# Kernel tuning notes

Hardware: AMD Instinct MI355X
Metric: run time of the kernel (lower is better)

The kernel has to match this reference:

```python
"""Hybrid decoder layer: macaron half-step SwiGLU FFNs around a Hymba-style parallel-head-group token mixer.

The mixer splits its width between two head groups that read the same normalised input:
  A) LongNet-style dilated sliding-window softmax attention (NoPE, causal), mixing the
     dilation configs (128,1), (512,4), (2048,16) weighted by their softmax denominators;
  B) gated DeltaNet (Qwen3-Next style): short causal conv on q/k/v, L2-normalised q/k,
     per-head decay and beta, chunked delta rule, gated RMSNorm on the output.
Inputs: x (BATCH, SEQ, D_MODEL) float32 plus parameters. Output: (BATCH, SEQ, D_MODEL).
"""
import math
import jax, jax.numpy as jnp
from jax import lax
import numpy as np

D_MODEL = 4096
BATCH = 4
SEQ = 2048
DEPTH = 1

D_FF = 11008
ATTN_HEAD_DIM = 128
N_ATTN_HEADS = D_MODEL // (2 * ATTN_HEAD_DIM)
D_ATTN = N_ATTN_HEADS * ATTN_HEAD_DIM
DILATED_CONFIGS = ((128, 1), (512, 4), (2048, 16))
ATTN_BLOCK = 128
DN_HEAD_DIM = 128
N_DN_HEADS = D_MODEL // (2 * DN_HEAD_DIM)
D_DN = N_DN_HEADS * DN_HEAD_DIM
CONV_WIDTH = 4
CHUNK = 64
D_MIX = D_ATTN + D_DN
IN_SPLITS = (D_ATTN, D_ATTN, D_ATTN, 3 * D_DN, D_DN, N_DN_HEADS, N_DN_HEADS)
D_IN_PROJ = sum(IN_SPLITS)
EPS = 1e-6


def _rmsnorm(x, w):
    xf = x.astype(jnp.float32)
    y = xf * lax.rsqrt(jnp.mean(xf * xf, axis=-1, keepdims=True) + EPS)
    return (y * w.astype(jnp.float32)).astype(x.dtype)


def _swiglu(h, w_gate, w_up, w_down):
    return (jax.nn.silu(h @ w_gate) * (h @ w_up)) @ w_down


def _band_attention(q, k, v, steps):
    """Causal sliding window over a (residue-class) sequence: query l sees keys l-steps..l.
    q,k,v: (G, L, H, Dh). Returns running max m (G,L,H), unnormalised numerator (G,L,H,Dh),
    denominator (G,L,H), all float32 and relative to m."""
    G, L, H, Dh = q.shape
    nb = -(-L // ATTN_BLOCK)
    lp = nb * ATTN_BLOCK
    qb = jnp.pad(q, ((0, 0), (0, lp - L), (0, 0), (0, 0))).reshape(G, nb, ATTN_BLOCK, H, Dh)

    def band(t):
        t = jnp.pad(t, ((0, 0), (ATTN_BLOCK, lp - L), (0, 0), (0, 0)))
        t = t.reshape(G, nb + 1, ATTN_BLOCK, H, Dh)
        return jnp.concatenate([t[:, :-1], t[:, 1:]], axis=2)

    kw, vw = band(k), band(v)
    s = jnp.einsum('gnqhd,gnkhd->gnhqk', qb, kw, preferred_element_type=jnp.float32) * (Dh ** -0.5)
    i = jnp.arange(ATTN_BLOCK)[:, None]
    j = jnp.arange(2 * ATTN_BLOCK)[None, :]
    dist = i + ATTN_BLOCK - j
    kpos = jnp.arange(nb)[:, None, None] * ATTN_BLOCK - ATTN_BLOCK + j
    valid = (dist >= 0) & (dist <= steps) & (kpos >= 0)
    s = jnp.where(valid[:, None], s, -jnp.inf)
    m = jnp.max(s, axis=-1, keepdims=True)
    p = jnp.exp(s - m)
    den = jnp.sum(p, axis=-1)
    num = jnp.einsum('gnhqk,gnkhd->gnqhd', p, vw.astype(jnp.float32))
    m = m[..., 0].transpose(0, 1, 3, 2).reshape(G, lp, H)[:, :L]
    den = den.transpose(0, 1, 3, 2).reshape(G, lp, H)[:, :L]
    num = num.reshape(G, lp, H, Dh)[:, :L]
    return m, num, den


def _dilated_attention(q, k, v):
    """q,k,v: (B,S,H,Dh). Query t attends t, t-d, ..., t-window for each (window,d);
    keys gathered by stride via residue classes t = l*d + r; configs merged by denominators."""
    B, S, H, Dh = q.shape
    ms, nums, dens = [], [], []
    for window, d in DILATED_CONFIGS:
        L = S // d

        def to_res(t):
            return t.reshape(B, L, d, H, Dh).transpose(0, 2, 1, 3, 4).reshape(B * d, L, H, Dh)

        def from_res(t):
            rest = t.shape[2:]
            return jnp.swapaxes(t.reshape(B, d, L, *rest), 1, 2).reshape(B, S, *rest)

        m, num, den = _band_attention(to_res(q), to_res(k), to_res(v), window // d)
        ms.append(from_res(m)); nums.append(from_res(num)); dens.append(from_res(den))
    m_all = jnp.stack(ms)
    w = jnp.exp(m_all - jnp.max(m_all, axis=0, keepdims=True))
    num = jnp.sum(w[..., None] * jnp.stack(nums), axis=0)
    den = jnp.sum(w * jnp.stack(dens), axis=0)
    return num / den[..., None]


def _causal_conv(x, w):
    """Depthwise causal conv. x: (B,S,C), w: (CONV_WIDTH, C)."""
    S = x.shape[1]
    xp = jnp.pad(x, ((0, 0), (CONV_WIDTH - 1, 0), (0, 0)))
    return sum(w[i] * xp[:, i:i + S] for i in range(CONV_WIDTH))


def _gated_delta_rule(q, k, v, g, beta):
    """Chunked gated delta rule. q,k: (B,S,H,Dk), v: (B,S,H,Dv), g (log decay), beta: (B,S,H).
    S_t = a_t (I - b_t k_t k_t^T) S_{t-1} + b_t k_t v_t^T,  o_t = S_t^T q_t."""
    B, S, H, Dk = q.shape
    Dv = v.shape[-1]
    N = S // CHUNK

    def chunks(t):
        return jnp.swapaxes(t.reshape(B, N, CHUNK, H, *t.shape[3:]), 2, 3)

    q, k, v, g, beta = (chunks(t.astype(jnp.float32)) for t in (q, k, v, g, beta))
    gc = jnp.cumsum(g, axis=-1)
    idx = jnp.arange(CHUNK)
    incl = idx[:, None] >= idx[None, :]
    strict = idx[:, None] > idx[None, :]
    decay = jnp.exp(jnp.where(incl, gc[..., :, None] - gc[..., None, :], -jnp.inf))
    kb = k * beta[..., None]
    kk = jnp.einsum('bnhid,bnhjd->bnhij', kb, k)
    a = jnp.where(strict, kk * decay, 0.0) + jnp.eye(CHUNK, dtype=jnp.float32)
    rhs = jnp.concatenate([kb * jnp.exp(gc)[..., None], v * beta[..., None]], axis=-1)
    sol = lax.linalg.triangular_solve(a, rhs, left_side=True, lower=True, unit_diagonal=True)
    w_c, u_c = sol[..., :Dk], sol[..., Dk:]
    qk = jnp.einsum('bnhid,bnhjd->bnhij', q, k) * decay
    q_dec = q * jnp.exp(gc)[..., None]
    k_dec = k * jnp.exp(gc[..., -1:] - gc)[..., None]
    g_last = jnp.exp(gc[..., -1])

    def step(state, xs):
        wc, uc, qkc, qdc, kdc, glc = xs
        v_new = uc - jnp.einsum('bhcd,bhdv->bhcv', wc, state)
        o = jnp.einsum('bhcd,bhdv->bhcv', qdc, state) + jnp.einsum('bhij,bhjv->bhiv', qkc, v_new)
        state = state * glc[..., None, None] + jnp.einsum('bhcd,bhcv->bhdv', kdc, v_new)
        return state, o

    xs = tuple(jnp.moveaxis(t, 1, 0) for t in (w_c, u_c, qk, q_dec, k_dec, g_last))
    state0 = jnp.zeros((B, H, Dk, Dv), jnp.float32)
    _, o = lax.scan(step, state0, xs)
    return o.transpose(1, 0, 3, 2, 4).reshape(B, S, H, Dv)


def _hybrid_mixer(h, w_in, conv_w, a_log, dt_bias, dn_norm, w_out):
    B, S, _ = h.shape
    proj = h @ w_in
    cuts = [int(c) for c in np.cumsum(IN_SPLITS)[:-1]]
    aq, ak, av, dqkv, dz, db, da = jnp.split(proj, cuts, axis=-1)
    heads_a = lambda t: t.reshape(B, S, N_ATTN_HEADS, ATTN_HEAD_DIM)
    attn = _dilated_attention(heads_a(aq), heads_a(ak), heads_a(av))
    attn = attn.reshape(B, S, D_ATTN).astype(h.dtype)
    dqkv = jax.nn.silu(_causal_conv(dqkv, conv_w))
    dq, dk, dv = jnp.split(dqkv, 3, axis=-1)
    heads_b = lambda t: t.reshape(B, S, N_DN_HEADS, DN_HEAD_DIM).astype(jnp.float32)
    dq, dk, dv = heads_b(dq), heads_b(dk), heads_b(dv)
    l2 = lambda t: t * lax.rsqrt(jnp.sum(t * t, axis=-1, keepdims=True) + EPS)
    dq = l2(dq) * (DN_HEAD_DIM ** -0.5)
    dk = l2(dk)
    beta = jax.nn.sigmoid(db.astype(jnp.float32))
    g = -jnp.exp(a_log.astype(jnp.float32)) * jax.nn.softplus(da.astype(jnp.float32) + dt_bias.astype(jnp.float32))
    o = _gated_delta_rule(dq, dk, dv, g, beta)
    o = o * lax.rsqrt(jnp.mean(o * o, axis=-1, keepdims=True) + EPS) * dn_norm.astype(jnp.float32)
    o = o * jax.nn.silu(heads_b(dz))
    dn = o.reshape(B, S, D_DN).astype(h.dtype)
    return jnp.concatenate([attn, dn], axis=-1) @ w_out


def setup_inputs(seed: int = 0) -> dict:
    key = jax.random.key(seed)
    ks = jax.random.split(key, 20)
    f32 = jnp.float32
    nrm = lambda k, shape, fan_in: jax.random.normal(k, shape, f32) * fan_in ** -0.5
    gain = lambda k, n: 1.0 + 0.05 * jax.random.normal(k, (n,), f32)
    dt = jnp.exp(jax.random.uniform(ks[9], (N_DN_HEADS,), f32, math.log(1e-3), math.log(1e-1)))
    return {
        "x": jax.random.normal(ks[0], (BATCH, SEQ, D_MODEL), f32),
        "ffn1_norm": gain(ks[1], D_MODEL),
        "ffn1_w_gate": nrm(ks[2], (D_MODEL, D_FF), D_MODEL),
        "ffn1_w_up": nrm(ks[3], (D_MODEL, D_FF), D_MODEL),
        "ffn1_w_down": nrm(ks[4], (D_FF, D_MODEL), D_FF),
        "mix_norm": gain(ks[5], D_MODEL),
        "w_in": nrm(ks[6], (D_MODEL, D_IN_PROJ), D_MODEL),
        "conv_w": nrm(ks[7], (CONV_WIDTH, 3 * D_DN), CONV_WIDTH),
        "a_log": jnp.log(jax.random.uniform(ks[8], (N_DN_HEADS,), f32, 1.0, 16.0)),
        "dt_bias": dt + jnp.log(-jnp.expm1(-dt)),
        "dn_norm": gain(ks[10], DN_HEAD_DIM),
        "w_out": nrm(ks[11], (D_MIX, D_MODEL), D_MIX),
        "ffn2_norm": gain(ks[12], D_MODEL),
        "ffn2_w_gate": nrm(ks[13], (D_MODEL, D_FF), D_MODEL),
        "ffn2_w_up": nrm(ks[14], (D_MODEL, D_FF), D_MODEL),
        "ffn2_w_down": nrm(ks[15], (D_FF, D_MODEL), D_FF),
        "final_norm": gain(ks[16], D_MODEL),
    }


def reference(x, ffn1_norm, ffn1_w_gate, ffn1_w_up, ffn1_w_down, mix_norm, w_in, conv_w,
              a_log, dt_bias, dn_norm, w_out, ffn2_norm, ffn2_w_gate, ffn2_w_up, ffn2_w_down,
              final_norm):
    h = x
    for _ in range(DEPTH):
        h = h + 0.5 * _swiglu(_rmsnorm(h, ffn1_norm), ffn1_w_gate, ffn1_w_up, ffn1_w_down)
        h = h + _hybrid_mixer(_rmsnorm(h, mix_norm), w_in, conv_w, a_log, dt_bias, dn_norm, w_out)
        h = h + 0.5 * _swiglu(_rmsnorm(h, ffn2_norm), ffn2_w_gate, ffn2_w_up, ffn2_w_down)
    return _rmsnorm(h, final_norm)
```

## Files before the change

### kernel.hip

```cpp
#include <hip/hip_runtime.h>
#include <cstdio>
#include <cstdint>

#ifndef ONE_LAUNCH
#define ONE_LAUNCH 1
#endif
#ifndef PROBE_X
#define PROBE_X 0
#endif
#ifndef PROBE_RESETQ
#define PROBE_RESETQ 0
#endif
#ifndef DEFER_AT
#define DEFER_AT 5
#endif
#ifndef PROBE_BARS
#define PROBE_BARS 0
#endif
#ifndef QORDER
#define QORDER 1
#endif
#ifndef PROBE_REP
#define PROBE_REP -1
#endif
// ... 234 lines not shown
        cur = nxt; cA = nA; cB = nB; ++ui;
        if constexpr (ALIGN_EPI) { if (wr == 1) PG8_BAR; }
    }
    PG8_WAIT_V(0);
    if constexpr (!ALIGN_EPI) { if (wr == 0) PG8_BAR; }
    PG8_BAR;
    if constexpr (Epi::AFTER_DRAIN) { E.fused(acc, cur, wr, wc, fr, fq, lds, wid, lane); S.done(cur); }
#undef PG8_SA
#undef PG8_SB
#undef PG8_STAGE
#undef PG8_STAGE_NT
#undef PG8_LDA
#undef PG8_LDB
#undef PG8_MMA
#undef PG8_WAIT_V
#undef PG8_WAIT_L
#undef PG8_BAR
#undef PG8_SCHED
}
}

constexpr size_t MiB = 1u << 20;
constexpr size_t WS_CTL = 0, CTL_ZERO_BYTES = 1 * MiB;
constexpr size_t WS_SSQ = 256 * 1024;
constexpr size_t WS_BETA = 2 * MiB, WS_G = WS_BETA + 512 * 1024, WS_GL = 3 * MiB;
constexpr size_t WS_WGU1 = 4 * MiB, WS_WD1 = WS_WGU1 + 176 * MiB, WS_WIN = WS_WD1 + 88 * MiB, WS_WOUT = WS_WIN + 115 * MiB, WS_WGU2 = WS_WOUT + 33 * MiB, WS_WD2 = WS_WGU2 + 176 * MiB;
constexpr size_t WS_XB = WS_WD2 + 88 * MiB;
constexpr size_t WS_ACT = WS_XB + 66 * MiB;
constexpr size_t WS_PROJ = WS_ACT + 174 * MiB;
constexpr size_t WS_CONCAT = WS_PROJ + 226 * MiB;
constexpr size_t WS_QN = WS_CONCAT + 66 * MiB, WS_KN = WS_QN + 32 * MiB, WS_VN = WS_KN + 32 * MiB;
constexpr size_t WS_ORAW = WS_VN + 32 * MiB;
constexpr size_t WS_END = WS_ORAW + 64 * MiB;
static_assert((size_t)2048 * 59904 <= 174 * MiB && (size_t)2 * FF * LDD * 2 <= 176 * MiB && (size_t)D * LDF * 2 <= 88 * MiB && (size_t)NPROJ * LDD * 2 <= 115 * MiB && (size_t)D * LDD * 2 <= 33 * MiB && (size_t)M * LDD * 2 <= 66 * MiB && (size_t)M * LDF * 2 <= 174 * MiB && (size_t)M * LDP * 2 <= 226 * MiB, "d_ws map");
constexpr int CW_BAR = 4096;
constexpr int CW_AQ = 8192;

constexpr int RING_BYTES = 131072;
constexpr int P0_SCR_BYTES = 8 * 64 * 65 * 4;
constexpr int LDSCTL_OFF = 163328, MISC_OFF = LDSCTL_OFF + 320;
constexpr int LDS_BYTES = 163840;
static_assert(P0_SCR_BYTES <= LDSCTL_OFF && MISC_OFF + 128 <= LDS_BYTES, "LDS map");

#define GAS __attribute__((address_space(1)))
#define LAS __attribute__((address_space(3)))
typedef unsigned short bf16;
typedef float f32x4 __attribute__((ext_vector_type(4)));
typedef float f32x2 __attribute__((ext_vector_type(2)));
typedef float f32x16 __attribute__((ext_vector_type(16)));
typedef unsigned u32x4 __attribute__((ext_vector_type(4)));
typedef unsigned u32x2 __attribute__((ext_vector_type(2)));
typedef short bf16x8 __attribute__((ext_vector_type(8)));
constexpr int NWAVES = 8;

__device__ __forceinline__ unsigned pk2(float lo, float hi) { return pg8::cvt_pk_bf16(lo, hi); }
__device__ __forceinline__ float bf_lo(unsigned w) { return __uint_as_float(w << 16); }
__device__ __forceinline__ float bf_hi(unsigned w) { return __uint_as_float(w & 0xffff0000u); }
__device__ __forceinline__ float bf2f(bf16 v) { return __uint_as_float(((unsigned)v) << 16); }
__device__ __forceinline__ float wave_sum(float v) {
#pragma unroll
    for (int o = 1; o < 64; o <<= 1) v += __shfl_xor(v, o);
    return v;
}
__device__ __forceinline__ float wave_max(float v) {
#pragma unroll
    for (int o = 1; o < 64; o <<= 1) v = fmaxf(v, __shfl_xor(v, o));
    return v;
// ... 182 lines not shown
      __syncthreads();
      for (int j = 0; j < nt; ++j) {
          const bool more = j + 1 < nt;
          if (more) { int tok = ((kB + 32 * (j + 1) + row) << 2) + rd; tok = tok < SEQ - 1 ? tok : SEQ - 1; const bf16* kp = kbase + (size_t)tok * LDP + 8 * ch; const bf16* vp = vbase + (size_t)tok * LDP + 8 * ch;
              kr0 = *(const u32x4*)kp; kr1 = *(const u32x4*)(kp + 8); vr0 = *(const u32x4*)vp; vr1 = *(const u32x4*)(vp + 8); }
          const LAS unsigned char* tb = gb + (j & 1) * TILE;
          att_tile(tb, tb + ATT_KS_BYTES, kB + 32 * j, lq, i, hh, troff, qf, oacc, mrun, lrun);
          if (more) { LAS unsigned char* nb = gb + ((j + 1) & 1) * TILE; LAS u32x4* kd = (LAS u32x4*)(nb + row * 272 + 16 * ch); kd[0] = kr0; kd[1] = kr1;
              LAS u32x4* vd = (LAS u32x4*)(nb + ATT_KS_BYTES + row * 320 + 16 * ch); vd[0] = vr0; vd[1] = vr1; }
          __syncthreads();
      } }
    { const int kC = l0 - 128 > 0 ? l0 - 128 : 0, nt = (l0 + 31 - kC) / 32 + 1, lq = l0 + i;
      LAS unsigned char* wb = L + wave * TILE;
      u32x4 kst[8], vst[8];
#define ATT_LOADC(K0) do { _Pragma("unroll") for (int jj_ = 0; jj_ < 8; ++jj_) { int tok_ = (((K0) + 4 * jj_ + g16) << 4) + rho; tok_ = tok_ < SEQ - 1 ? tok_ : SEQ - 1; \
        kst[jj_] = *(const u32x4*)(kbase + (size_t)tok_ * LDP + 8 * i16); vst[jj_] = *(const u32x4*)(vbase + (size_t)tok_ * LDP + 8 * i16); } } while (0)
      for (int j = 0; j < nt; ++j) {
          ATT_LOADC(kC + 32 * j);
#pragma unroll
          for (int jj = 0; jj < 8; ++jj) { *(LAS u32x4*)(wb + (4 * jj + g16) * 272 + i16 * 16) = kst[jj]; *(LAS u32x4*)(wb + ATT_KS_BYTES + (4 * jj + g16) * 320 + i16 * 16) = vst[jj]; }
          att_tile(wb, wb + ATT_KS_BYTES, kC + 32 * j, lq, i, hh, troff, qf, oacc, mrun, lrun);
      }
#undef ATT_LOADC
    }
    const float inv = 1.0f / lrun;
    bf16* op = CONCAT + (rowbase + tq) * LDD + h * HD + 4 * hh;
#pragma unroll
    for (int dt = 0; dt < 4; ++dt)
#pragma unroll
        for (int g = 0; g < 4; ++g) { u32x2 w; w.x = cvtpk_c(oacc[dt][4 * g] * inv, oacc[dt][4 * g + 1] * inv); w.y = cvtpk_c(oacc[dt][4 * g + 2] * inv, oacc[dt][4 * g + 3] * inv);
            *(u32x2*)(op + 32 * dt + 8 * g) = w; }
}

constexpr int DN_NW = 0, DN_QD = 16896, DN_QK = 33792, DN_KDT = 42496, DN_BLK = 59904;
constexpr int CL_KS = 0, CL_QS = 17408, CL_KT = 34816, CL_VT = 53248, CL_AS = 71680, CL_TW = 89088, CL_TU = 98304, CL_TB = 107520, CL_QK = 116736, CL_TT = 125440, CL_A10 = 128000, CL_GC = 130560, CL_END = 131072;
static_assert(CL_END <= LDSCTL_OFF && 2 * DN_BLK <= LDSCTL_OFF, "DeltaNet LDS maps");
__device__ __forceinline__ int crow16(int reg, int hh) { return (reg & 3) + 8 * (reg >> 2) + 4 * hh; }
__device__ __forceinline__ bf16x8 ld_perm(const LAS unsigned char* p) {
    const v4i16_t lo = *(const LAS v4i16_t*)p, hi = *(const LAS v4i16_t*)(p + 16); return __builtin_shufflevector(lo, hi, 0, 1, 2, 3, 4, 5, 6, 7); }

__device__ __forceinline__ void dn_chunk_local(int unit, const bf16* PROJ, const float* conv_w, const float* GLOG, const float* BETA, unsigned char* blocks, float* Ubuf, float* GL,
                                               LAS unsigned char* L, int tid, int lane, int wave) {
    asm volatile("" : "+v"(tid), "+v"(lane), "+s"(wave));
    const int n = unit & 31, bh = unit >> 5, h = bh & 15, b = bh >> 4, hh = lane >> 5;
    const int m0 = b * SEQ + 64 * n;
    unsigned char* blk = blocks + (size_t)unit * DN_BLK;
    LAS float* cws = (LAS float*)(L + CL_AS);
    LAS float* gcs = (LAS float*)(L + CL_GC); LAS float* betas = gcs + 64;
    for (int e = tid; e < 3 * 4 * 128; e += 512) { const int seg = e >> 9, tap = (e >> 7) & 3, ch = e & 127; cws[e] = conv_w[tap * 6144 + seg * 2048 + h * HD + ch]; }
    float gcv = GLOG[(size_t)(m0 + lane) * 16 + h];
#pragma unroll
    for (int o = 1; o < 64; o <<= 1) { const float t = __shfl_up(gcv, o); if (lane >= o) gcv += t; }
    const float gc_last = __shfl(gcv, 63);
    if (wave == 0) { gcs[lane] = gcv; betas[lane] = BETA[(size_t)(m0 + lane) * 16 + h]; }
    __syncthreads();
    { const int tt = tid >> 3, cg = tid & 7, t = 64 * n + tt;
      const float egc = __expf(__shfl(gcv, tt));
#pragma unroll
      for (int seg = 0; seg < 3; ++seg) {
          float a[16];
#pragma unroll
          for (int e = 0; e < 16; ++e) a[e] = 0.f;
#pragma unroll
          for (int tap = 0; tap < 4; ++tap) { if (t - 3 + tap >= 0) {
              const bf16* pr = PROJ + (size_t)(m0 + tt - 3 + tap) * LDP + PJ_DQKV + seg * 2048 + h * HD + 16 * cg;
              const u32x4 x0 = *(const u32x4*)pr, x1 = *(const u32x4*)(pr + 8);
              const LAS f32x4* w4 = (const LAS f32x4*)(cws + (seg * 4 + tap) * 128 + 16 * cg);
              const f32x4 w0 = w4[0], w1 = w4[1], w2 = w4[2], w3 = w4[3];
              a[0] += w0[0] * bf_lo(x0.x); a[1] += w0[1] * bf_hi(x0.x); a[2] += w0[2] * bf_lo(x0.y); a[3] += w0[3] * bf_hi(x0.y);
              a[4] += w1[0] * bf_lo(x0.z); a[5] += w1[1] * bf_hi(x0.z); a[6] += w1[2] * bf_lo(x0.w); a[7] += w1[3] * bf_hi(x0.w);
              a[8] += w2[0] * bf_lo(x1.x); a[9] += w2[1] * bf_hi(x1.x); a[10] += w2[2] * bf_lo(x1.y); a[11] += w2[3] * bf_hi(x1.y);
              a[12] += w3[0] * bf_lo(x1.z); a[13] += w3[1] * bf_hi(x1.z); a[14] += w3[2] * bf_lo(x1.w); a[15] += w3[3] * bf_hi(x1.w); } }
          float ss = 0.f;
#pragma unroll
// ... 55 lines not shown
                for (int j4 = 0; j4 < (i + 4) / 4; ++j4) nxt[j4] = *(const LAS f32x4*)(Ab + (i + 1) * 68 + 4 * j4); }
            float s0 = (i == c) ? 1.f : 0.f, s1 = 0.f;
#pragma unroll
            for (int j4 = 0; j4 < (i + 3) / 4; ++j4) {
#pragma unroll
                for (int e = 0; e < 4; ++e) { const int jj = 4 * j4 + e; if (jj < i) { if (jj & 1) s1 -= cur[j4][e] * t[jj]; else s0 -= cur[j4][e] * t[jj]; } } }
            t[i] = s0 + s1;
#pragma unroll
            for (int q = 0; q < 8; ++q) cur[q] = nxt[q];
            asm volatile("" : "+v"(t[i]) :: "memory");
        }
        const float csu = betas[cf], csw = csu * __expf(gcs[cf]);
        LAS bf16* Tw = (LAS bf16*)(L + CL_TW); LAS bf16* Tu = (LAS bf16*)(L + CL_TU); LAS bf16* Tb = (LAS bf16*)(L + CL_TB);
#pragma unroll
        for (int i = 0; i < 32; ++i) { const int rf = 32 * half + i;
            Tw[rf * 72 + cf] = (bf16)(cvtpk_c(t[i] * csw, 0.f) & 0xffffu); Tu[rf * 72 + cf] = (bf16)(cvtpk_c(t[i] * csu, 0.f) & 0xffffu);
            if (half == 1) { Tb[rf * 72 + cf] = (bf16)(cvtpk_c(t[i], 0.f) & 0xffffu); Tw[i * 72 + cf] = 0; Tu[i * 72 + cf] = 0; } }
        if (half == 0) { LAS u32x4* tt4 = (LAS u32x4*)(L + CL_TT + c * 80);
#pragma unroll
            for (int q = 0; q < 4; ++q) { u32x4 w; w.x = cvtpk_c(t[8 * q], t[8 * q + 1]); w.y = cvtpk_c(t[8 * q + 2], t[8 * q + 3]); w.z = cvtpk_c(t[8 * q + 4], t[8 * q + 5]); w.w = cvtpk_c(t[8 * q + 6], t[8 * q + 7]); tt4[q] = w; } }
        f32x16 xacc, tacc;
#pragma unroll
        for (int i = 0; i < 16; ++i) { xacc[i] = 0.f; tacc[i] = 0.f; }
#pragma unroll
        for (int s = 0; s < 2; ++s) xacc = __builtin_amdgcn_mfma_f32_32x32x16_bf16(*(const LAS bf16x8*)(L + CL_A10 + c * 80 + 32 * s + 16 * hh), *(const LAS bf16x8*)(L + CL_TT + c * 80 + 32 * s + 16 * hh), xacc, 0, 0, 0);
#pragma unroll
        for (int s = 0; s < 2; ++s) tacc = __builtin_amdgcn_mfma_f32_32x32x16_bf16(ld_perm(L + CL_TB + (32 + c) * 144 + (32 + 16 * s + 4 * hh) * 2), pack_step(xacc, s), tacc, 0, 0, 0);
        const float c0u = betas[c], c0w = c0u * __expf(gcs[c]);
#pragma unroll
        for (int reg = 0; reg < 16; ++reg) { const int i = 32 + crow16(reg, hh); const float v = -tacc[reg];
            Tw[i * 72 + c] = (bf16)(cvtpk_c(v * c0w, 0.f) & 0xffffu); Tu[i * 72 + c] = (bf16)(cvtpk_c(v * c0u, 0.f) & 0xffffu); }
    } else {
        const int t7 = tid - 64;
        for (int e = t7; e < 8704 / 8; e += 448) *(u32x2*)(blk + DN_QK + 8 * e) = *(const LAS u32x2*)(L + CL_QK + 8 * e);
        for (int e = t7; e < 128 * 8; e += 448) { const int dk = e >> 3, c8 = e & 7;
            const u32x4 kk = *(const LAS u32x4*)(L + CL_KT + dk * 144 + 16 * ((c8 + (dk >> 4)) & 7));
            const LAS float* gp = gcs + 8 * c8; float kd[8];
#pragma unroll
            for (int q = 0; q < 8; ++q) kd[q] = __expf(gc_last - gp[q]);
            u32x2 o0, o1; o0.x = cvtpk_c(bf_lo(kk.x) * kd[0], bf_hi(kk.x) * kd[1]); o0.y = cvtpk_c(bf_lo(kk.y) * kd[2], bf_hi(kk.y) * kd[3]);
            o1.x = cvtpk_c(bf_lo(kk.z) * kd[4], bf_hi(kk.z) * kd[5]); o1.y = cvtpk_c(bf_lo(kk.w) * kd[6], bf_hi(kk.w) * kd[7]);
            u32x2* g = (u32x2*)(blk + DN_KDT + dk * 136 + 16 * c8); g[0] = o0; g[1] = o1; }
        if (t7 == 0) GL[unit] = __expf(gc_last);
    }
    __syncthreads();
    { const int r = lane & 31;
      { const int dkt = wave >> 1, it = wave & 1, dk = 32 * dkt + r;
        f32x16 acc;
#pragma unroll
        for (int i = 0; i < 16; ++i) acc[i] = 0.f;
#pragma unroll
        for (int s = 0; s < 4; ++s) acc = __builtin_amdgcn_mfma_f32_32x32x16_bf16(*(const LAS bf16x8*)(L + CL_KT + dk * 144 + 16 * ((2 * s + hh + (dk >> 4)) & 7)),
                                                                                  *(const LAS bf16x8*)(L + CL_TW + (32 * it + r) * 144 + 32 * s + 16 * hh), acc, 0, 0, 0);
        LAS unsigned char* wp = L + CL_KS + (32 * it + r) * 264 + (32 * dkt + 4 * hh) * 2;
#pragma unroll
        for (int g = 0; g < 4; ++g) { u32x2 w; w.x = cvtpk_c(-acc[4 * g], -acc[4 * g + 1]); w.y = cvtpk_c(-acc[4 * g + 2], -acc[4 * g + 3]); *(LAS u32x2*)(wp + 16 * g) = w; } }
      { const int it = wave >> 2, dvt = wave & 3, dv = 32 * dvt + r;
        f32x16 acc;
#pragma unroll
        for (int i = 0; i < 16; ++i) acc[i] = 0.f;
#pragma unroll
        for (int s = 0; s < 4; ++s) acc = __builtin_amdgcn_mfma_f32_32x32x16_bf16(*(const LAS bf16x8*)(L + CL_TU + (32 * it + r) * 144 + 32 * s + 16 * hh),
                                                                                  *(const LAS bf16x8*)(L + CL_VT + dv * 144 + 16 * ((2 * s + hh + (dv >> 4)) & 7)), acc, 0, 0, 0);
        float* up = Ubuf + (size_t)unit * 8192 + (dvt * 2 + it) * 1024 + lane;
#pragma unroll
        for (int reg = 0; reg < 16; ++reg) up[64 * reg] = acc[reg]; } }
    __syncthreads();
    for (int e = tid; e < 16896 / 16; e += 512) *(u32x4*)(blk + DN_NW + 16 * e) = *(const LAS u32x4*)(L + CL_KS + 16 * e);
    __syncthreads();
}

__device__ __forceinline__ void dn_gate_rows(int bh, const float* ORAW, const bf16* PROJ, const float* dn_norm, bf16* CONCAT, int lane, int wave) {
    const int h = bh & 15, b = bh >> 4, sub = lane >> 4, c = 8 * (lane & 15);
    const f32x4 g0 = *(const f32x4*)(dn_norm + c), g1 = *(const f32x4*)(dn_norm + c + 4);
    for (int t0 = wave * 256; t0 < wave * 256 + 256; t0 += 16) {
        f32x4 o0[4], o1[4]; u32x4 zz[4];
#pragma unroll
        for (int u = 0; u < 4; ++u) { const size_t m = (size_t)b * SEQ + t0 + 4 * u + sub; const float* op = ORAW + m * 2048 + h * HD + c;
            o0[u] = *(const f32x4*)op; o1[u] = *(const f32x4*)(op + 4); zz[u] = *(const u32x4*)(PROJ + m * LDP + PJ_DZ + h * HD + c); }
#pragma unroll
        for (int u = 0; u < 4; ++u) { const size_t m = (size_t)b * SEQ + t0 + 4 * u + sub;
            float ss = (o0[u][0] * o0[u][0] + o0[u][1] * o0[u][1]) + (o0[u][2] * o0[u][2] + o0[u][3] * o0[u][3]) + (o1[u][0] * o1[u][0] + o1[u][1] * o1[u][1]) + (o1[u][2] * o1[u][2] + o1[u][3] * o1[u][3]);
            ss += __shfl_xor(ss, 1); ss += __shfl_xor(ss, 2); ss += __shfl_xor(ss, 4); ss += __shfl_xor(ss, 8);
            const float r = rsqrtf(ss * (1.0f / HD) + EPS);
            u32x4 w;
            w.x = pk2(o0[u][0] * r * g0[0] * pg8::silu_f(bf_lo(zz[u].x)), o0[u][1] * r * g0[1] * pg8::silu_f(bf_hi(zz[u].x)));
            w.y = pk2(o0[u][2] * r * g0[2] * pg8::silu_f(bf_lo(zz[u].y)), o0[u][3] * r * g0[3] * pg8::silu_f(bf_hi(zz[u].y)));
            w.z = pk2(o1[u][0] * r * g1[0] * pg8::silu_f(bf_lo(zz[u].z)), o1[u][1] * r * g1[1] * pg8::silu_f(bf_hi(zz[u].z)));
            w.w = pk2(o1[u][2] * r * g1[2] * pg8::silu_f(bf_lo(zz[u].w)), o1[u][3] * r * g1[3] * pg8::silu_f(bf_hi(zz[u].w)));
            *(u32x4*)(CONCAT + m * LDD + 2048 + h * HD + c) = w; }
    }
}
__device__ __forceinline__ void dn_scan(int bh, const unsigned char* blocks, const float* Ubuf, const float* GL, float* ORAW, LAS unsigned char* L, int tid, int lane, int wave) {
    const int h = bh & 15, b = bh >> 4;
    if (wave >= 4) {
        const unsigned char* src = blocks + (size_t)(bh * 32) * DN_BLK;
        { u32x4 v[15];
#pragma unroll
          for (int j = 0; j < 15; ++j) { const int e = tid - 256 + 256 * j; if (e < DN_BLK / 16) v[j] = *(const u32x4*)(src + 16 * e); }
#pragma unroll
          for (int j = 0; j < 15; ++j) { const int e = tid - 256 + 256 * j; if (e < DN_BLK / 16) *(LAS u32x4*)(L + 16 * e) = v[j]; } }
        for (int n = 0; n < 32; ++n) {
            __syncthreads();
            if (n + 1 < 32) { const unsigned char* sp = src + (size_t)(n + 1) * DN_BLK; LAS unsigned char* dst = L + ((n + 1) & 1) * DN_BLK;
                u32x4 v[15];
#pragma unroll
                for (int j = 0; j < 15; ++j) { const int e = tid - 256 + 256 * j; if (e < DN_BLK / 16) v[j] = *(const u32x4*)(sp + 16 * e); }
#pragma unroll
                for (int j = 0; j < 15; ++j) { const int e = tid - 256 + 256 * j; if (e < DN_BLK / 16) *(LAS u32x4*)(dst + 16 * e) = v[j]; } }
        }
        __syncthreads();
        return;
    }
    int r = lane & 31, hh = lane >> 5;
    f32x16 Sacc[4];
#pragma unroll
    for (int t = 0; t < 4; ++t)
#pragma unroll
        for (int i = 0; i < 16; ++i) Sacc[t][i] = 0.f;
    const float* up = Ubuf + (size_t)(bh * 32) * 8192 + (wave * 2) * 1024 + lane;
    float* op = ORAW + (size_t)(b * SEQ) * 2048 + h * HD + 32 * wave + r;
    for (int n = 0; n < 32; ++n) {
        f32x16 x0, x1;
#pragma unroll
        for (int reg = 0; reg < 16; ++reg) { x0[reg] = up[64 * reg]; x1[reg] = up[1024 + 64 * reg]; }
        const float gl = GL[bh * 32 + n];
        __syncthreads();
        const LAS unsigned char* B = L + (n & 1) * DN_BLK;
#pragma unroll
        for (int t = 0; t < 4; ++t)
#pragma unroll
            for (int s = 0; s < 2; ++s) { const bf16x8 sb = pack_step(Sacc[t], s); const int co = (32 * t + 16 * s + 4 * hh) * 2;
                x0 = __builtin_amdgcn_mfma_f32_32x32x16_bf16(ld_perm(B + DN_NW + r * 264 + co), sb, x0, 0, 0, 0);
                x1 = __builtin_amdgcn_mfma_f32_32x32x16_bf16(ld_perm(B + DN_NW + (32 + r) * 264 + co), sb, x1, 0, 0, 0); }
        const bf16x8 v00 = pack_step(x0, 0), v01 = pack_step(x0, 1), v10 = pack_step(x1, 0), v11 = pack_step(x1, 1);
        f32x16 o0, o1;
#pragma unroll
        for (int i = 0; i < 16; ++i) { o0[i] = 0.f; o1[i] = 0.f; }
#pragma unroll
        for (int t = 0; t < 4; ++t)
#pragma unroll
            for (int s = 0; s < 2; ++s) { const bf16x8 sb = pack_step(Sacc[t], s); const int co = (32 * t + 16 * s + 4 * hh) * 2;
                o0 = __builtin_amdgcn_mfma_f32_32x32x16_bf16(ld_perm(B + DN_QD + r * 264 + co), sb, o0, 0, 0, 0);
                o1 = __builtin_amdgcn_mfma_f32_32x32x16_bf16(ld_perm(B + DN_QD + (32 + r) * 264 + co), sb, o1, 0, 0, 0); }
        o0 = __builtin_amdgcn_mfma_f32_32x32x16_bf16(ld_perm(B + DN_QK + r * 136 + (4 * hh) * 2), v00, o0, 0, 0, 0);
        o0 = __builtin_amdgcn_mfma_f32_32x32x16_bf16(ld_perm(B + DN_QK + r * 136 + (16 + 4 * hh) * 2), v01, o0, 0, 0, 0);
        o1 = __builtin_amdgcn_mfma_f32_32x32x16_bf16(ld_perm(B + DN_QK + (32 + r) * 136 + (4 * hh) * 2), v00, o1, 0, 0, 0);
        o1 = __builtin_amdgcn_mfma_f32_32x32x16_bf16(ld_perm(B + DN_QK + (32 + r) * 136 + (16 + 4 * hh) * 2), v01, o1, 0, 0, 0);
        o1 = __builtin_amdgcn_mfma_f32_32x32x16_bf16(ld_perm(B + DN_QK + (32 + r) * 136 + (32 + 4 * hh) * 2), v10, o1, 0, 0, 0);
        o1 = __builtin_amdgcn_mfma_f32_32x32x16_bf16(ld_perm(B + DN_QK + (32 + r) * 136 + (48 + 4 * hh) * 2), v11, o1, 0, 0, 0);
#pragma unroll
        for (int reg = 0; reg < 16; ++reg) { const int i = crow16(reg, hh); op[(size_t)i * 2048] = o0[reg]; op[(size_t)(32 + i) * 2048] = o1[reg]; }
#pragma unroll
        for (int t = 0; t < 4; ++t) {
#pragma unroll
            for (int i = 0; i < 16; ++i) Sacc[t][i] *= gl;
            const LAS unsigned char* kp = B + DN_KDT + (32 * t + r) * 136 + (4 * hh) * 2;
            Sacc[t] = __builtin_amdgcn_mfma_f32_32x32x16_bf16(ld_perm(kp), v00, Sacc[t], 0, 0, 0);
            Sacc[t] = __builtin_amdgcn_mfma_f32_32x32x16_bf16(ld_perm(kp + 32), v01, Sacc[t], 0, 0, 0);
            Sacc[t] = __builtin_amdgcn_mfma_f32_32x32x16_bf16(ld_perm(kp + 64), v10, Sacc[t], 0, 0, 0);
            Sacc[t] = __builtin_amdgcn_mfma_f32_32x32x16_bf16(ld_perm(kp + 96), v11, Sacc[t], 0, 0, 0); }
        up += 8192; op += (size_t)64 * 2048;
    }
    __syncthreads();
}

struct Args { const float* in[17]; float* out; unsigned char* ws; int ph_lo, ph_hi; };
constexpr int NPH = 11;

__global__ void __launch_bounds__(NWAVES * 64, 2) fwd(Args args) {
    extern __shared__ __attribute__((aligned(16))) unsigned char lds[];
    LAS unsigned char* L = (LAS unsigned char*)lds;
    volatile LAS unsigned* MISC = (volatile LAS unsigned*)(L + MISC_OFF);
    const int wave = __builtin_amdgcn_readfirstlane((int)threadIdx.x >> 6);
    int lane = fresh_lane(), tid = wave * 64 + lane;
#define REFRESH_IDS() do { lane = fresh_lane(); tid = wave * 64 + lane; } while (0)
    const int G = gridDim.x; const int bx = blockIdx.x; const int vcu = (G % 8 == 0) ? (bx % 8) * (G / 8) + bx / 8 : bx;
    const int gw = vcu * NWAVES + wave, NGW = G * NWAVES;
    unsigned char* ws = args.ws;
    unsigned* ctl = (unsigned*)(ws + WS_CTL);
    const float* x = args.in[0];
    float* out = args.out;
    unsigned long long* ssq = (unsigned long long*)(ws + WS_SSQ);
    float* BETA = (float*)(ws + WS_BETA); float* GLOG = (float*)(ws + WS_G);
    bf16* Wgu1 = (bf16*)(ws + WS_WGU1); bf16* Wd1 = (bf16*)(ws + WS_WD1); bf16* Win = (bf16*)(ws + WS_WIN); bf16* Wout = (bf16*)(ws + WS_WOUT);
    bf16* Wgu2 = (bf16*)(ws + WS_WGU2); bf16* Wd2 = (bf16*)(ws + WS_WD2);
    bf16* XB = (bf16*)(ws + WS_XB); bf16* ACT = (bf16*)(ws + WS_ACT); bf16* PROJ = (bf16*)(ws + WS_PROJ); bf16* CONCAT = (bf16*)(ws + WS_CONCAT);
    unsigned char* DNB = ws + WS_ACT; float* UBUF = (float*)(ws + WS_QN); float* GLAST = (float*)(ws + WS_GL); float* ORAW = (float*)(ws + WS_ORAW);

    for (int u = tid; u < (LDS_BYTES - LDSCTL_OFF) / 4; u += NWAVES * 64) ((LAS unsigned*)(L + LDSCTL_OFF))[u] = 0u;
    __syncthreads();
    XcdBarrier bar; bar.bar = ctl + CW_BAR; bar.x = 0; bar.st = nullptr; bar.w = wave;
#if ONE_LAUNCH
    bar = xcd_barrier_post(ctl + CW_BAR, MISC + 8); bar.w = wave;
#define GRID_BAR() xcd_barrier(bar)
#else
#define GRID_BAR() do { } while (0)
#endif
    const int lo = args.ph_lo, hi = args.ph_hi;
#define IN(k) (lo <= (k) && (k) < hi)
#define BOTH(k) (IN(k) && IN((k) + 1))

    constexpr int T_GU = (D / 64) * (FF / 64), T_DN = (FF / 64) * (D / 64), NT_IN = (NPROJ + 63) / 64, T_IN = (D / 64) * NT_IN, T_OUT = (D / 64) * (D / 64);
    constexpr int NITEMS = 4 * T_GU + 2 * T_DN + T_IN + T_OUT, NI0 = 2 * T_GU + T_DN + T_IN, NCB = (NITEMS - NI0) / 64;
    static_assert((NITEMS - NI0) % 64 == 0, "deferred conversion tiles come in whole batches");
#define P0T_SET(x, pw_, pg_, pt_, pk_, pn_, pkk_, pnn_, pld_, pb_, po_) do { x##W = (pw_); x##G = (pg_); x##T = (pt_); x##K = (pk_); x##N = (pn_); x##k0 = (pkk_); x##n0 = (pnn_); x##ld = (pld_); x##blk = (pb_); x##off = (po_); } while (0)
#define P0T_RESOLVE(x, item) do { int r_ = (item); \
            if (r_ < 2 * T_GU) { const int wh_ = r_ / T_GU; r_ -= wh_ * T_GU; P0T_SET(x, args.in[2 + wh_], args.in[1], Wgu1, D, FF, 64 * (r_ / (FF / 64)), 64 * (r_ % (FF / 64)), LDD, 256, 128 * wh_); break; } r_ -= 2 * T_GU; \
            if (r_ < T_DN) { P0T_SET(x, args.in[4], nullptr, Wd1, FF, D, 64 * (r_ / (D / 64)), 64 * (r_ % (D / 64)), LDF, 128, 0); break; } r_ -= T_DN; \
            if (r_ < T_IN) { P0T_SET(x, args.in[6], args.in[5], Win, D, NPROJ, 64 * (r_ / NT_IN), 64 * (r_ % NT_IN), LDD, 128, 0); break; } r_ -= T_IN; \
            if (r_ < T_OUT) { P0T_SET(x, args.in[11], nullptr, Wout, D, D, 64 * (r_ / (D / 64)), 64 * (r_ % (D / 64)), LDD, 128, 0); break; } r_ -= T_OUT; \
            if (r_ < 2 * T_GU) { const int wh_ = r_ / T_GU; r_ -= wh_ * T_GU; P0T_SET(x, args.in[13 + wh_], args.in[12], Wgu2, D, FF, 64 * (r_ / (FF / 64)), 64 * (r_ % (FF / 64)), LDD, 256, 128 * wh_); break; } r_ -= 2 * T_GU; \
            P0T_SET(x, args.in[15], nullptr, Wd2, FF, D, 64 * (r_ / (D / 64)), 64 * (r_ % (D / 64)), LDF, 128, 0); } while (0)
#define P0_RUN(first, end, stride) do { if ((first) < (end)) { \
            f32x4 va[16], vb[16]; P0T_DECL(a); P0T_DECL(b); \
            P0T_RESOLVE(a, (first)); p0_load(aW, aN, ak0, an0, lane, va); \
            for (int it = (first); it < (end); it += 2 * (stride)) {             \
                const bool hb = it + (stride) < (end); if (hb) { P0T_RESOLVE(b, it + (stride)); p0_load(bW, bN, bk0, bn0, lane, vb); } \
                p0_finish(aT, aG, aN, ak0, an0, ald, ablk, aoff, lane, va, scr); \
                if (!hb) break; \
                const bool ha = it + 2 * (stride) < (end); if (ha) { P0T_RESOLVE(a, it + 2 * (stride)); p0_load(aW, aN, ak0, an0, lane, va); } \
// ... 36 lines not shown
        {
            for (int rt = bx; rt < M / 32; rt += G) {
                const int r = lane & 31, hh = lane >> 5;
                const bf16* ap = XB + (size_t)(32 * rt + r) * LDD + wave * 512 + 8 * hh;
                const bf16* bp = Win + (size_t)(NPROJ_MAIN + r) * LDD + wave * 512 + 8 * hh;
                f32x16 acc; for (int i = 0; i < 16; ++i) acc[i] = 0.f;
#pragma unroll 8
                for (int kk = 0; kk < 32; ++kk) { const bf16x8 a = *(const bf16x8*)(ap + 16 * kk), b = *(const bf16x8*)(bp + 16 * kk);
                    acc = __builtin_amdgcn_mfma_f32_32x32x16_bf16(a, b, acc, 0, 0, 0); }
                LAS float* red = (LAS float*)L;
                __syncthreads();
#pragma unroll
                for (int i = 0; i < 16; ++i) red[(wave * 64 + lane) * 16 + i] = acc[i];
                __syncthreads();
#pragma unroll
                for (int q = 0; q < 2; ++q) { const int idx = tid + 512 * q, ln = idx >> 4, reg = idx & 15; float s = 0.f;
#pragma unroll
                    for (int w = 0; w < 8; ++w) s += red[(w * 64 + ln) * 16 + reg];
                    const int col = ln & 31, rowi = (reg & 3) + 8 * (reg >> 2) + 4 * (ln >> 5), row = 32 * rt + rowi;
                    const float val = s * pg8::rstd_of(ssq + M, row);
                    if (col < 16) BETA[row * 16 + col] = 1.0f / (1.0f + __expf(-val));
                    else { const int h = col - 16; const float z = val + args.in[9][h]; const float sp = fmaxf(z, 0.f) + log1pf(__expf(-fabsf(z)));
                        GLOG[row * 16 + h] = -__expf(args.in[8][h]) * sp; } }
            }
            __syncthreads();
        }
        pg8::Gemm g{XB, Win, M, NPROJ_MAIN, D, LDD, LDD}; pg8::StaticOrder S; S.init(M, NPROJ_MAIN, G, bx);
        pg8::EpiProj E{PROJ, ssq + M};
        pg8::gemm_phase<pg8::EpiProj, pg8::StaticOrder, true, true>(L, g, S, E, wave);
        if (BOTH(3)) GRID_BAR();
    }
    if (IN(4)) {
        REFRESH_IDS();
        for (int unit = vcu; unit < 2048; unit += G) dn_chunk_local(unit, PROJ, args.in[7], GLOG, BETA, DNB, UBUF, GLAST, L, tid, lane, wave);
        if (BOTH(4)) GRID_BAR();
    }
    if (IN(5)) {
        REFRESH_IDS();
        if (vcu < 64) { dn_scan(vcu, DNB, UBUF, GLAST, ORAW, L, tid, lane, wave);
            REFRESH_IDS(); dn_gate_rows(vcu, ORAW, PROJ, args.in[10], CONCAT, lane, wave); REFRESH_IDS(); }
        { LAS float* scr = (LAS float*)(L + wave * (64 * 65 * 4));
          for (;;) {
            __syncthreads();
            if (tid == 0) MISC[16] = __hip_atomic_fetch_add(ctl + CW_AQ, 1u, __ATOMIC_RELAXED, __HIP_MEMORY_SCOPE_AGENT);
            __syncthreads();
            const unsigned q = MISC[16]; if (q >= 512u + (DEFER_AT == 5 ? (unsigned)NCB : 0u)) break;
            REFRESH_IDS();
#if QORDER == 0
            const bool conv = DEFER_AT == 5 ? (q < 1024u ? (q & 1u) != 0u : true) : false; const int idx = DEFER_AT == 5 ? (q < 1024u ? (int)(q >> 1) : (int)(q - 512u)) : (int)q;
#elif QORDER == 1
            const bool conv = q >= 512u; const int idx = conv ? (int)(q - 512u) : (int)q;
#else
            const bool conv = q < (unsigned)NCB; const int idx = conv ? (int)q : (int)(q - (unsigned)NCB);
#endif
            if (!conv) attn_wg(PROJ, CONCAT, idx, L, tid, lane, wave);
            else {
                const int first = NI0 + idx * 64 + wave;
                f32x4 va[16], vb[16]; P0T_DECL(a); P0T_DECL(b);
#define CV_LA(k) do { P0T_RESOLVE(a, first + 8 * (k)); p0_load(aW, aN, ak0, an0, lane, va); } while (0)
#define CV_LB(k) do { P0T_RESOLVE(b, first + 8 * (k)); p0_load(bW, bN, bk0, bn0, lane, vb); } while (0)
#define CV_FA() p0_finish(aT, aG, aN, ak0, an0, ald, ablk, aoff, lane, va, scr)
#define CV_FB() p0_finish(bT, bG, bN, bk0, bn0, bld, bblk, boff, lane, vb, scr)
                CV_LA(0); CV_LB(1); CV_FA(); CV_LA(2); CV_FB(); CV_LB(3); CV_FA(); CV_LA(4); CV_FB(); CV_LB(5); CV_FA(); CV_LA(6); CV_FB(); CV_LB(7); CV_FA(); CV_FB();
#undef CV_LA
#undef CV_LB
#undef CV_FA
#undef CV_FB
            }
          } }
        if (BOTH(5)) GRID_BAR();
    }
    if (IN(7)) {
        REFRESH_IDS();
        pg8::Gemm g{CONCAT, Wout, M, D, D, LDD, LDD}; pg8::StaticOrder S; S.init(M, D, G, bx);
        pg8::EpiResid<true> E{out, out, XB, ssq + 2 * M, 1.0f};
        pg8::gemm_phase<pg8::EpiResid<true>, pg8::StaticOrder, true, true>(L, g, S, E, wave);
        if (BOTH(7)) GRID_BAR();
    }
    if (IN(8)) {
        REFRESH_IDS();
        pg8::Gemm g{XB, Wgu2, M, 2 * FF, D, LDD, LDD}; pg8::StaticOrder S; S.init(M, 2 * FF, G, bx);
        pg8::EpiGateUp E{ACT, ssq + 2 * M};
        pg8::gemm_phase<pg8::EpiGateUp, pg8::StaticOrder, true, true>(L, g, S, E, wave);
        if (BOTH(8)) GRID_BAR();
    }
    if (IN(9)) {
        REFRESH_IDS();
        pg8::Gemm g{ACT, Wd2, M, D, FF, LDF, LDF}; pg8::StaticOrder S; S.init(M, D, G, bx);
        pg8::EpiResid<true, false> E{out, out, XB, ssq + 3 * M, 0.5f};
        pg8::gemm_phase<pg8::EpiResid<true, false>, pg8::StaticOrder, true, true>(L, g, S, E, wave);
        if (BOTH(9)) GRID_BAR();
    }
    if (IN(10)) {
        REFRESH_IDS();
        const float* fn = args.in[16];
        for (int row = gw; row < M; row += NGW) {
// ... 70 lines not shown
```

Measured before the change: 5.297 ms.

## Pack DeltaNet U and decay into chunk blocks as bf16, deepen scan prefetch

The per-chunk U matrix is now stored as bf16 inside each chunk's block image, and the chunk's last decay factor goes into spare bytes of the QK region. This replaces the separate float32 U buffer and GL array. The serial DeltaNet scan prefetches three chunks ahead through registers for both the LDS block images and the U fragments, which aims to hide global-load latency on the critical path. The deferred weight-conversion work queue also splits its last quarter into smaller 16-tile items to balance the tail. The bf16 U adds rounding error in the delta-rule state update.

```diff
diff --git a/kernel.hip b/kernel.hip
--- a/kernel.hip
+++ b/kernel.hip
@@ -290,7 +290,7 @@
 constexpr size_t WS_QN = WS_CONCAT + 66 * MiB, WS_KN = WS_QN + 32 * MiB, WS_VN = WS_KN + 32 * MiB;
 constexpr size_t WS_ORAW = WS_VN + 32 * MiB;
 constexpr size_t WS_END = WS_ORAW + 64 * MiB;
-static_assert((size_t)2048 * 59904 <= 174 * MiB && (size_t)2 * FF * LDD * 2 <= 176 * MiB && (size_t)D * LDF * 2 <= 88 * MiB && (size_t)NPROJ * LDD * 2 <= 115 * MiB && (size_t)D * LDD * 2 <= 33 * MiB && (size_t)M * LDD * 2 <= 66 * MiB && (size_t)M * LDF * 2 <= 174 * MiB && (size_t)M * LDP * 2 <= 226 * MiB, "d_ws map");
+static_assert((size_t)2048 * 76288 <= 174 * MiB && (size_t)2 * FF * LDD * 2 <= 176 * MiB && (size_t)D * LDF * 2 <= 88 * MiB && (size_t)NPROJ * LDD * 2 <= 115 * MiB && (size_t)D * LDD * 2 <= 33 * MiB && (size_t)M * LDD * 2 <= 66 * MiB && (size_t)M * LDF * 2 <= 174 * MiB && (size_t)M * LDP * 2 <= 226 * MiB, "d_ws map");
 constexpr int CW_BAR = 4096;
 constexpr int CW_AQ = 8192;
 
@@ -539,14 +539,15 @@
             *(u32x2*)(op + 32 * dt + 8 * g) = w; }
 }
 
-constexpr int DN_NW = 0, DN_QD = 16896, DN_QK = 33792, DN_KDT = 42496, DN_BLK = 59904;
+constexpr int DN_NW = 0, DN_QD = 16896, DN_QK = 33792, DN_KDT = 42496, DN_U = 59904, DN_BLK = 76288;
+constexpr int DN_GL = DN_QK + 128, DN_LBLK = 61440;
 constexpr int CL_KS = 0, CL_QS = 17408, CL_KT = 34816, CL_VT = 53248, CL_AS = 71680, CL_TW = 89088, CL_TU = 98304, CL_TB = 107520, CL_QK = 116736, CL_TT = 125440, CL_A10 = 128000, CL_GC = 130560, CL_END = 131072;
-static_assert(CL_END <= LDSCTL_OFF && 2 * DN_BLK <= LDSCTL_OFF, "DeltaNet LDS maps");
+static_assert(CL_END <= LDSCTL_OFF && 2 * 61440 <= LDSCTL_OFF, "DeltaNet LDS maps");
 __device__ __forceinline__ int crow16(int reg, int hh) { return (reg & 3) + 8 * (reg >> 2) + 4 * hh; }
 __device__ __forceinline__ bf16x8 ld_perm(const LAS unsigned char* p) {
     const v4i16_t lo = *(const LAS v4i16_t*)p, hi = *(const LAS v4i16_t*)(p + 16); return __builtin_shufflevector(lo, hi, 0, 1, 2, 3, 4, 5, 6, 7); }
 
-__device__ __forceinline__ void dn_chunk_local(int unit, const bf16* PROJ, const float* conv_w, const float* GLOG, const float* BETA, unsigned char* blocks, float* Ubuf, float* GL,
+__device__ __forceinline__ void dn_chunk_local(int unit, const bf16* PROJ, const float* conv_w, const float* GLOG, const float* BETA, unsigned char* blocks,
                                                LAS unsigned char* L, int tid, int lane, int wave) {
     asm volatile("" : "+v"(tid), "+v"(lane), "+s"(wave));
     const int n = unit & 31, bh = unit >> 5, h = bh & 15, b = bh >> 4, hh = lane >> 5;
@@ -668,7 +669,7 @@
             Tw[i * 72 + c] = (bf16)(cvtpk_c(v * c0w, 0.f) & 0xffffu); Tu[i * 72 + c] = (bf16)(cvtpk_c(v * c0u, 0.f) & 0xffffu); }
     } else {
         const int t7 = tid - 64;
-        for (int e = t7; e < 8704 / 8; e += 448) *(u32x2*)(blk + DN_QK + 8 * e) = *(const LAS u32x2*)(L + CL_QK + 8 * e);
+        for (int e = t7; e < 8704 / 8; e += 448) { u32x2 v = *(const LAS u32x2*)(L + CL_QK + 8 * e); if (e == 16) v.x = __float_as_uint(__expf(gc_last)); *(u32x2*)(blk + DN_QK + 8 * e) = v; }
         for (int e = t7; e < 128 * 8; e += 448) { const int dk = e >> 3, c8 = e & 7;
             const u32x4 kk = *(const LAS u32x4*)(L + CL_KT + dk * 144 + 16 * ((c8 + (dk >> 4)) & 7));
             const LAS float* gp = gcs + 8 * c8; float kd[8];
@@ -677,7 +678,6 @@
             u32x2 o0, o1; o0.x = cvtpk_c(bf_lo(kk.x) * kd[0], bf_hi(kk.x) * kd[1]); o0.y = cvtpk_c(bf_lo(kk.y) * kd[2], bf_hi(kk.y) * kd[3]);
             o1.x = cvtpk_c(bf_lo(kk.z) * kd[4], bf_hi(kk.z) * kd[5]); o1.y = cvtpk_c(bf_lo(kk.w) * kd[6], bf_hi(kk.w) * kd[7]);
             u32x2* g = (u32x2*)(blk + DN_KDT + dk * 136 + 16 * c8); g[0] = o0; g[1] = o1; }
-        if (t7 == 0) GL[unit] = __expf(gc_last);
     }
     __syncthreads();
     { const int r = lane & 31;
@@ -698,9 +698,9 @@
 #pragma unroll
         for (int s = 0; s < 4; ++s) acc = __builtin_amdgcn_mfma_f32_32x32x16_bf16(*(const LAS bf16x8*)(L + CL_TU + (32 * it + r) * 144 + 32 * s + 16 * hh),
                                                                                   *(const LAS bf16x8*)(L + CL_VT + dv * 144 + 16 * ((2 * s + hh + (dv >> 4)) & 7)), acc, 0, 0, 0);
-        float* up = Ubuf + (size_t)unit * 8192 + (dvt * 2 + it) * 1024 + lane;
-#pragma unroll
-        for (int reg = 0; reg < 16; ++reg) up[64 * reg] = acc[reg]; } }
+        u32x4 w0, w1; w0.x = cvtpk_c(acc[0], acc[1]); w0.y = cvtpk_c(acc[2], acc[3]); w0.z = cvtpk_c(acc[4], acc[5]); w0.w = cvtpk_c(acc[6], acc[7]);
+        w1.x = cvtpk_c(acc[8], acc[9]); w1.y = cvtpk_c(acc[10], acc[11]); w1.z = cvtpk_c(acc[12], acc[13]); w1.w = cvtpk_c(acc[14], acc[15]);
+        u32x4* up = (u32x4*)(blk + DN_U + ((dvt * 2 + it) * 64 + lane) * 32); up[0] = w0; up[1] = w1; } }
     __syncthreads();
     for (int e = tid; e < 16896 / 16; e += 512) *(u32x4*)(blk + DN_NW + 16 * e) = *(const LAS u32x4*)(L + CL_KS + 16 * e);
     __syncthreads();
@@ -727,25 +727,25 @@
             *(u32x4*)(CONCAT + m * LDD + 2048 + h * HD + c) = w; }
     }
 }
-__device__ __forceinline__ void dn_scan(int bh, const unsigned char* blocks, const float* Ubuf, const float* GL, float* ORAW, LAS unsigned char* L, int tid, int lane, int wave) {
+__device__ __forceinline__ void dn_scan(int bh, const unsigned char* blocks, float* ORAW, LAS unsigned char* L, int tid, int lane, int wave) {
     const int h = bh & 15, b = bh >> 4;
+    const unsigned char* src = blocks + (size_t)(bh * 32) * DN_BLK;
+    constexpr int NLD = DN_LBLK / 16 / 256;
+    static_assert(DN_LBLK % 4096 == 0 && DN_LBLK >= DN_U && DN_LBLK <= DN_BLK, "block image");
     if (wave >= 4) {
-        const unsigned char* src = blocks + (size_t)(bh * 32) * DN_BLK;
-        { u32x4 v[15];
-#pragma unroll
-          for (int j = 0; j < 15; ++j) { const int e = tid - 256 + 256 * j; if (e < DN_BLK / 16) v[j] = *(const u32x4*)(src + 16 * e); }
-#pragma unroll
-          for (int j = 0; j < 15; ++j) { const int e = tid - 256 + 256 * j; if (e < DN_BLK / 16) *(LAS u32x4*)(L + 16 * e) = v[j]; } }
-        for (int n = 0; n < 32; ++n) {
-            __syncthreads();
-            if (n + 1 < 32) { const unsigned char* sp = src + (size_t)(n + 1) * DN_BLK; LAS unsigned char* dst = L + ((n + 1) & 1) * DN_BLK;
-                u32x4 v[15];
-#pragma unroll
-                for (int j = 0; j < 15; ++j) { const int e = tid - 256 + 256 * j; if (e < DN_BLK / 16) v[j] = *(const u32x4*)(sp + 16 * e); }
-#pragma unroll
-                for (int j = 0; j < 15; ++j) { const int e = tid - 256 + 256 * j; if (e < DN_BLK / 16) *(LAS u32x4*)(dst + 16 * e) = v[j]; } }
-        }
+        const int e0 = tid - 256;
+        u32x4 ra[NLD], rb[NLD], rc[NLD];
+#define DN_LD(R, BLKI) do { const unsigned char* sp_ = src + (size_t)((BLKI) < 31 ? (BLKI) : 31) * DN_BLK; _Pragma("unroll") for (int j_ = 0; j_ < NLD; ++j_) R[j_] = *(const u32x4*)(sp_ + 16 * e0 + 4096 * j_); } while (0)
+#define DN_ST(R, P) do { LAS unsigned char* dp_ = L + (P) * DN_LBLK; _Pragma("unroll") for (int j_ = 0; j_ < NLD; ++j_) *(LAS u32x4*)(dp_ + 16 * e0 + 4096 * j_) = R[j_]; } while (0)
+        DN_LD(ra, 0); DN_LD(rb, 1); DN_LD(rc, 2);
+        DN_ST(ra, 0); DN_LD(ra, 3);
+#define DN_STEP(N, R) do { __syncthreads(); DN_ST(R, ((N) + 1) & 1); DN_LD(R, (N) + 4); } while (0)
+        for (int n = 0; n < 30; n += 3) { DN_STEP(n, rb); DN_STEP(n + 1, rc); DN_STEP(n + 2, ra); }
+        DN_STEP(30, rb); DN_STEP(31, rc);
         __syncthreads();
+#undef DN_STEP
+#undef DN_ST
+#undef DN_LD
         return;
     }
     int r = lane & 31, hh = lane >> 5;
@@ -754,15 +754,22 @@
     for (int t = 0; t < 4; ++t)
 #pragma unroll
         for (int i = 0; i < 16; ++i) Sacc[t][i] = 0.f;
-    const float* up = Ubuf + (size_t)(bh * 32) * 8192 + (wave * 2) * 1024 + lane;
     float* op = ORAW + (size_t)(b * SEQ) * 2048 + h * HD + 32 * wave + r;
+    const unsigned char* ugp = src + DN_U + ((wave * 2) * 64 + lane) * 32;
+    u32x4 ua0, ua1, ua2, ua3, ub0, ub1, ub2, ub3, uc0, uc1, uc2, uc3;
+#define DN_ULD(A0, A1, A2, A3, BLKI) do { const u32x4* p_ = (const u32x4*)(ugp + (size_t)((BLKI) < 31 ? (BLKI) : 31) * DN_BLK); A0 = p_[0]; A1 = p_[1]; A2 = p_[128]; A3 = p_[129]; } while (0)
+    DN_ULD(ua0, ua1, ua2, ua3, 0); DN_ULD(ub0, ub1, ub2, ub3, 1); DN_ULD(uc0, uc1, uc2, uc3, 2);
     for (int n = 0; n < 32; ++n) {
+        __syncthreads();
+        const LAS unsigned char* B = L + (n & 1) * DN_LBLK;
+        const float gl = *(const LAS float*)(B + DN_GL);
         f32x16 x0, x1;
-#pragma unroll
-        for (int reg = 0; reg < 16; ++reg) { x0[reg] = up[64 * reg]; x1[reg] = up[1024 + 64 * reg]; }
-        const float gl = GL[bh * 32 + n];
-        __syncthreads();
-        const LAS unsigned char* B = L + (n & 1) * DN_BLK;
+        { const u32x4 a0 = ua0, a1 = ua1, b0 = ua2, b1 = ua3;
+          x0[0] = bf_lo(a0.x); x0[1] = bf_hi(a0.x); x0[2] = bf_lo(a0.y); x0[3] = bf_hi(a0.y); x0[4] = bf_lo(a0.z); x0[5] = bf_hi(a0.z); x0[6] = bf_lo(a0.w); x0[7] = bf_hi(a0.w);
+          x0[8] = bf_lo(a1.x); x0[9] = bf_hi(a1.x); x0[10] = bf_lo(a1.y); x0[11] = bf_hi(a1.y); x0[12] = bf_lo(a1.z); x0[13] = bf_hi(a1.z); x0[14] = bf_lo(a1.w); x0[15] = bf_hi(a1.w);
+          x1[0] = bf_lo(b0.x); x1[1] = bf_hi(b0.x); x1[2] = bf_lo(b0.y); x1[3] = bf_hi(b0.y); x1[4] = bf_lo(b0.z); x1[5] = bf_hi(b0.z); x1[6] = bf_lo(b0.w); x1[7] = bf_hi(b0.w);
+          x1[8] = bf_lo(b1.x); x1[9] = bf_hi(b1.x); x1[10] = bf_lo(b1.y); x1[11] = bf_hi(b1.y); x1[12] = bf_lo(b1.z); x1[13] = bf_hi(b1.z); x1[14] = bf_lo(b1.w); x1[15] = bf_hi(b1.w); }
+        ua0 = ub0; ua1 = ub1; ua2 = ub2; ua3 = ub3; ub0 = uc0; ub1 = uc1; ub2 = uc2; ub3 = uc3; DN_ULD(uc0, uc1, uc2, uc3, n + 3);
 #pragma unroll
         for (int t = 0; t < 4; ++t)
 #pragma unroll
@@ -796,8 +803,9 @@
             Sacc[t] = __builtin_amdgcn_mfma_f32_32x32x16_bf16(ld_perm(kp + 32), v01, Sacc[t], 0, 0, 0);
             Sacc[t] = __builtin_amdgcn_mfma_f32_32x32x16_bf16(ld_perm(kp + 64), v10, Sacc[t], 0, 0, 0);
             Sacc[t] = __builtin_amdgcn_mfma_f32_32x32x16_bf16(ld_perm(kp + 96), v11, Sacc[t], 0, 0, 0); }
-        up += 8192; op += (size_t)64 * 2048;
-    }
+        op += (size_t)64 * 2048;
+    }
+#undef DN_ULD
     __syncthreads();
 }
 
@@ -822,7 +830,7 @@
     bf16* Wgu1 = (bf16*)(ws + WS_WGU1); bf16* Wd1 = (bf16*)(ws + WS_WD1); bf16* Win = (bf16*)(ws + WS_WIN); bf16* Wout = (bf16*)(ws + WS_WOUT);
     bf16* Wgu2 = (bf16*)(ws + WS_WGU2); bf16* Wd2 = (bf16*)(ws + WS_WD2);
     bf16* XB = (bf16*)(ws + WS_XB); bf16* ACT = (bf16*)(ws + WS_ACT); bf16* PROJ = (bf16*)(ws + WS_PROJ); bf16* CONCAT = (bf16*)(ws + WS_CONCAT);
-    unsigned char* DNB = ws + WS_ACT; float* UBUF = (float*)(ws + WS_QN); float* GLAST = (float*)(ws + WS_GL); float* ORAW = (float*)(ws + WS_ORAW);
+    unsigned char* DNB = ws + WS_ACT; float* ORAW = (float*)(ws + WS_ORAW);
 
     for (int u = tid; u < (LDS_BYTES - LDSCTL_OFF) / 4; u += NWAVES * 64) ((LAS unsigned*)(L + LDSCTL_OFF))[u] = 0u;
     __syncthreads();
@@ -925,19 +933,20 @@
     }
     if (IN(4)) {
         REFRESH_IDS();
-        for (int unit = vcu; unit < 2048; unit += G) dn_chunk_local(unit, PROJ, args.in[7], GLOG, BETA, DNB, UBUF, GLAST, L, tid, lane, wave);
+        for (int unit = vcu; unit < 2048; unit += G) dn_chunk_local(unit, PROJ, args.in[7], GLOG, BETA, DNB, L, tid, lane, wave);
         if (BOTH(4)) GRID_BAR();
     }
     if (IN(5)) {
         REFRESH_IDS();
-        if (vcu < 64) { dn_scan(vcu, DNB, UBUF, GLAST, ORAW, L, tid, lane, wave);
+        if (vcu < 64) { dn_scan(vcu, DNB, ORAW, L, tid, lane, wave);
             REFRESH_IDS(); dn_gate_rows(vcu, ORAW, PROJ, args.in[10], CONCAT, lane, wave); REFRESH_IDS(); }
         { LAS float* scr = (LAS float*)(L + wave * (64 * 65 * 4));
           for (;;) {
             __syncthreads();
             if (tid == 0) MISC[16] = __hip_atomic_fetch_add(ctl + CW_AQ, 1u, __ATOMIC_RELAXED, __HIP_MEMORY_SCOPE_AGENT);
             __syncthreads();
-            const unsigned q = MISC[16]; if (q >= 512u + (DEFER_AT == 5 ? (unsigned)NCB : 0u)) break;
+            constexpr int NB64 = (NCB * 3) / 4, NB16 = (NCB - NB64) * 4;
+            const unsigned q = MISC[16]; if (q >= 512u + (DEFER_AT == 5 ? (unsigned)(NB64 + NB16) : 0u)) break;
             REFRESH_IDS();
 #if QORDER == 0
             const bool conv = DEFER_AT == 5 ? (q < 1024u ? (q & 1u) != 0u : true) : false; const int idx = DEFER_AT == 5 ? (q < 1024u ? (int)(q >> 1) : (int)(q - 512u)) : (int)q;
@@ -948,13 +957,14 @@
 #endif
             if (!conv) attn_wg(PROJ, CONCAT, idx, L, tid, lane, wave);
             else {
-                const int first = NI0 + idx * 64 + wave;
+                const bool small = idx >= NB64; const int first = NI0 + (small ? NB64 * 64 + (idx - NB64) * 16 : idx * 64) + wave;
                 f32x4 va[16], vb[16]; P0T_DECL(a); P0T_DECL(b);
 #define CV_LA(k) do { P0T_RESOLVE(a, first + 8 * (k)); p0_load(aW, aN, ak0, an0, lane, va); } while (0)
 #define CV_LB(k) do { P0T_RESOLVE(b, first + 8 * (k)); p0_load(bW, bN, bk0, bn0, lane, vb); } while (0)
 #define CV_FA() p0_finish(aT, aG, aN, ak0, an0, ald, ablk, aoff, lane, va, scr)
 #define CV_FB() p0_finish(bT, bG, bN, bk0, bn0, bld, bblk, boff, lane, vb, scr)
-                CV_LA(0); CV_LB(1); CV_FA(); CV_LA(2); CV_FB(); CV_LB(3); CV_FA(); CV_LA(4); CV_FB(); CV_LB(5); CV_FA(); CV_LA(6); CV_FB(); CV_LB(7); CV_FA(); CV_FB();
+                if (small) { CV_LA(0); CV_LB(1); CV_FA(); CV_FB(); }
+                else { CV_LA(0); CV_LB(1); CV_FA(); CV_LA(2); CV_FB(); CV_LB(3); CV_FA(); CV_LA(4); CV_FB(); CV_LB(5); CV_FA(); CV_LA(6); CV_FB(); CV_LB(7); CV_FA(); CV_FB(); }
 #undef CV_LA
 #undef CV_LB
 #undef CV_FA
```

New measurement: 5.229 ms. No clear change (-1.3%).
